# Kernel tuning notes

Hardware: AMD Instinct MI355X
Metric: run time of the kernel (lower is better)

## Reference

```python
"""One layer of a hybrid streaming-encoder trunk with parallel head groups (Hymba-style).

Inputs:
  x : (BATCH, SEQ, D_MODEL) float32 residual stream
  c : (BATCH, D_MODEL) float32 per-sequence conditioning vector
  per-layer parameters stacked on a leading DEPTH axis
Output:
  (BATCH, SEQ, D_MODEL) float32

Layer l:
  (shift1, scale1, gate1, shift2, scale2, gate2) = silu(c) @ W_ada + b_ada
  h = RMSNorm(x) * (1 + scale1) + shift1
  z = h @ W_in  -> columns partitioned into [q | k | v | forget logits | conv GLU input]
  head group A (forgetting attention): per-head QK-RMSNorm, logits q.k/sqrt(d) + F[t] - F[s],
      F = cumsum(log sigmoid(w_f.x + b_f)), frame-causal mask, swept in 128-query blocks
  head group B (Conformer conv module): GLU -> causal depthwise conv (width 31)
      -> LayerNorm over channels -> swish
  each group output RMS-normalised with a learned per-channel gain (beta), concatenated,
  projected once by W_out (which also serves as the conv module's final pointwise projection)
  x = x + gate1 * out
  h = RMSNorm(x) * (1 + scale2) + shift2
  x = x + gate2 * (relu(h @ W1) ** 2 @ W2)
"""
import jax, jax.numpy as jnp
from jax import lax

D_MODEL = 1024
BATCH = 2
SEQ = 16384
DEPTH = 1

CHUNK = 64
Q_BLOCK = 2 * CHUNK
ATTN_WIDTH = D_MODEL // 2
CONV_WIDTH = D_MODEL - ATTN_WIDTH
HEAD_DIM = 64
N_HEADS = ATTN_WIDTH // HEAD_DIM
CONV_KERNEL = 31
D_FF = 4 * D_MODEL
IN_WIDTH = 3 * ATTN_WIDTH + N_HEADS + 2 * CONV_WIDTH
EPS = 1e-6


def _rmsnorm(x, g):
    xf = x.astype(jnp.float32)
    y = xf * lax.rsqrt(jnp.mean(xf * xf, axis=-1, keepdims=True) + EPS)
    return (y * g.astype(jnp.float32)).astype(x.dtype)


def _layernorm(x, g, b):
    xf = x.astype(jnp.float32)
    mu = jnp.mean(xf, axis=-1, keepdims=True)
    var = jnp.mean(jnp.square(xf - mu), axis=-1, keepdims=True)
    y = (xf - mu) * lax.rsqrt(var + EPS)
    return (y * g.astype(jnp.float32) + b.astype(jnp.float32)).astype(x.dtype)


def _fox_attention(q, k, v, log_f):
    """Forgetting attention. q,k,v: (B,S,H,Dh); log_f: (B,S,H) float32. Returns (B,S,H*Dh)."""
    B, S, H, Dh = q.shape
    nb = S // Q_BLOCK
    F = jnp.cumsum(log_f, axis=1).transpose(0, 2, 1)
    qh = q.transpose(0, 2, 1, 3)
    kh = k.transpose(0, 2, 1, 3)
    vh = v.transpose(0, 2, 1, 3)
    q_blocks = qh.reshape(B, H, nb, Q_BLOCK, Dh).transpose(2, 0, 1, 3, 4)
    F_blocks = F.reshape(B, H, nb, Q_BLOCK).transpose(2, 0, 1, 3)
    k_pos = jnp.arange(S)
    scale = HEAD_DIM ** -0.5

    def block(args):
        qb, Fb, i = args
        logits = jnp.einsum('bhqd,bhkd->bhqk', qb, kh).astype(jnp.float32) * scale
        logits = logits + Fb[..., None] - F[:, :, None, :]
        q_pos = i * Q_BLOCK + jnp.arange(Q_BLOCK)
        mask = k_pos[None, :] <= q_pos[:, None]
        logits = jnp.where(mask[None, None], logits, -jnp.inf)
        p = jax.nn.softmax(logits, axis=-1)
        return jnp.einsum('bhqk,bhkd->bhqd', p.astype(vh.dtype), vh)

    out = lax.map(block, (q_blocks, F_blocks, jnp.arange(nb)))
    return out.transpose(1, 0, 3, 2, 4).reshape(B, S, H * Dh)


def _causal_depthwise_conv(u, w, b):
    """u: (B,S,C); w: (K,C); b: (C,). Left-padded depthwise convolution over positions."""
    K, C = w.shape
    u_pad = jnp.pad(u, ((0, 0), (K - 1, 0), (0, 0)))
    y = lax.conv_general_dilated(u_pad, w[:, None, :], window_strides=(1,), padding='VALID',
                                 dimension_numbers=('NWC', 'WIO', 'NWC'),
                                 feature_group_count=C)
    return y + b


def setup_inputs(seed: int = 0) -> dict:
    key = jax.random.key(seed)
    ks = jax.random.split(key, 20)
    f32 = jnp.float32
    L, D, A, Cw, H = DEPTH, D_MODEL, ATTN_WIDTH, CONV_WIDTH, N_HEADS
    nrm = lambda k, shape, s: jax.random.normal(k, shape, f32) * s
    return {
        "x": jax.random.normal(ks[0], (BATCH, SEQ, D), f32),
        "c": jax.random.normal(ks[1], (BATCH, D), f32),
        "w_ada": nrm(ks[2], (L, D, 6 * D), 0.5 * D ** -0.5),
        "b_ada": nrm(ks[3], (L, 6 * D), 0.02),
        "norm1_g": 1.0 + nrm(ks[4], (L, D), 0.02),
        "w_in": nrm(ks[5], (L, D, IN_WIDTH), D ** -0.5),
        "q_norm_g": 1.0 + nrm(ks[6], (L, HEAD_DIM), 0.02),
        "k_norm_g": 1.0 + nrm(ks[7], (L, HEAD_DIM), 0.02),
        "b_f": jax.random.uniform(ks[8], (L, H), f32, minval=1.0, maxval=6.0),
        "conv_w": nrm(ks[9], (L, CONV_KERNEL, Cw), CONV_KERNEL ** -0.5),
        "conv_b": nrm(ks[10], (L, Cw), 0.02),
        "conv_ln_g": 1.0 + nrm(ks[11], (L, Cw), 0.02),
        "conv_ln_b": nrm(ks[12], (L, Cw), 0.02),
        "beta_attn": 1.0 + nrm(ks[13], (L, A), 0.02),
        "beta_conv": 1.0 + nrm(ks[14], (L, Cw), 0.02),
        "w_out": nrm(ks[15], (L, D, D), D ** -0.5),
        "norm2_g": 1.0 + nrm(ks[16], (L, D), 0.02),
        "w_ff1": nrm(ks[17], (L, D, D_FF), D ** -0.5),
        "w_ff2": nrm(ks[18], (L, D_FF, D), D_FF ** -0.5),
    }


def reference(x, c, w_ada, b_ada, norm1_g, w_in, q_norm_g, k_norm_g, b_f, conv_w, conv_b,
              conv_ln_g, conv_ln_b, beta_attn, beta_conv, w_out, norm2_g, w_ff1, w_ff2):
    B, S, D = x.shape
    A, H = ATTN_WIDTH, N_HEADS
    split_pts = [A, 2 * A, 3 * A, 3 * A + H]
    for l in range(DEPTH):
        mod = jax.nn.silu(c) @ w_ada[l] + b_ada[l]
        sh1, sc1, g1, sh2, sc2, g2 = [m[:, None, :] for m in jnp.split(mod, 6, axis=-1)]

        h = _rmsnorm(x, norm1_g[l]) * (1 + sc1) + sh1
        z = h @ w_in[l]
        q, k, v, fg, conv_in = jnp.split(z, split_pts, axis=-1)

        q = _rmsnorm(q.reshape(B, S, H, HEAD_DIM), q_norm_g[l])
        k = _rmsnorm(k.reshape(B, S, H, HEAD_DIM), k_norm_g[l])
        v = v.reshape(B, S, H, HEAD_DIM)
        log_f = jax.nn.log_sigmoid(fg.astype(jnp.float32) + b_f[l].astype(jnp.float32))
        attn = _fox_attention(q, k, v, log_f)

        a_lin, a_gate = jnp.split(conv_in, 2, axis=-1)
        u = a_lin * jax.nn.sigmoid(a_gate)
        u = _causal_depthwise_conv(u, conv_w[l], conv_b[l])
        u = jax.nn.silu(_layernorm(u, conv_ln_g[l], conv_ln_b[l]))

        merged = jnp.concatenate([_rmsnorm(attn, beta_attn[l]), _rmsnorm(u, beta_conv[l])], axis=-1)
        x = x + g1 * (merged @ w_out[l])

        h = _rmsnorm(x, norm2_g[l]) * (1 + sc2) + sh2
        x = x + g2 * (jnp.square(jax.nn.relu(h @ w_ff1[l])) @ w_ff2[l])
    return x
```

## Files before the change

### kernel.hip

```cpp
#include <hip/hip_runtime.h>
#include <hip/hip_cooperative_groups.h>
#include <cstdio>
#include <cstdint>
namespace pg8 {
#define PG8_LAS __attribute__((address_space(3)))
typedef unsigned short bf16_t;
typedef short bf16x8 __attribute__((ext_vector_type(8)));
typedef float f32x4 __attribute__((ext_vector_type(4)));
typedef unsigned u32x4 __attribute__((ext_vector_type(4)));
constexpr int BM = 256, BK = 64, HALF = 128, HTB = HALF * BK * 2  , STAGE_BYTES = 8 * HTB, NXCD = 8, WGM = 8;

__host__ __device__ __forceinline__ int lds_byte(int r, int c) { const int st = (r >> 4) * 2 + (c >> 5), rr = r & 15, cc = c & 31, ob = rr * 64 + cc * 2; return st * 1024 + (ob ^ (((ob >> 9) & 1) << 5)); }
__host__ __device__ __forceinline__ void stage_rc(int b, int& R, int& C) { const int st = b / 1024, sb = b % 1024, swz = sb ^ (((sb >> 9) & 1) << 5); R = (st >> 1) * 16 + swz / 64; C = (st & 1) * 32 + (swz % 64) / 2; }
__host__ __device__ __forceinline__ int perm32(int rho) { const int n = rho >> 4, i = rho & 15; return 8 * (i >> 2) + 4 * n + (i & 3); }

struct Unit { int pm, pn; };
struct Gemm { const bf16_t* A; const bf16_t* Bt; int M, N, K; };

struct StaticOrder {
    int nM, nN, nwg, G, c;
    __host__ __device__ void init(int M, int N, int G_, int c_) { nM = M / BM; nN = N / BM; nwg = nM * nN; G = G_; c = c_; }
    __host__ __device__ bool next(int i, Unit& u) const {
        const long L = (long)i * G + c; if (L >= nwg) return false;
        int wgid = (int)L; { const int q = nwg / NXCD, r = nwg % NXCD, xcd = wgid % NXCD, off = wgid / NXCD; wgid = (xcd < r ? xcd * (q + 1) : r * (q + 1) + (xcd - r) * q) + off; }
// ... 398 lines not shown
    GAPB(o[1]=__builtin_amdgcn_mfma_f32_32x32x16_bf16(PAF(3),VFR(7),o[1],0,0,0), C1,12,GL,P1,12); \
    }while(0)
  int t=1;
  #undef CMASK
  #define CMASK(P0,P1,t) do{}while(0)
  for(;t+5<NT;t+=2){
    STEP(pB0,pB1,pA0,pA1,t,true,true,true);     WAIT_BAR(2); RESC(); ROT();
    STEP(pA0,pA1,pB0,pB1,t+1,true,true,true);   WAIT_BAR(2); RESC(); ROT();
  }
  #undef CMASK
  #define CMASK(P0,P1,t) do{int jb_=(t)-(NT-4); if(jb_>=0)cmask(P0,P1,jb_,qrel,hi);}while(0)
  #define ENDW(tt) do{ if((tt)+3<NT){WAIT_BAR(2);} else if((tt)+2<NT){WAIT_BAR(1);} else {WAIT_BAR(0);} }while(0)
  for(;t+1<NT;t+=2){
    STEP(pB0,pB1,pA0,pA1,t,(t+3<NT),(t+1<NT),(t+1<NT));       ENDW(t);   RESC(); ROT();
    STEP(pA0,pA1,pB0,pB1,t+1,(t+4<NT),(t+2<NT),(t+2<NT));     ENDW(t+1); RESC(); ROT();
  }
  STEP(pB0,pB1,pA0,pA1,NT-1,false,false,false); RESC();
  { float sacc=pB0[0]+pB0[1]; _Pragma("unroll") for(int r=2;r<16;++r)sacc+=pB0[r]; _Pragma("unroll") for(int r=0;r<16;++r)sacc+=pB1[r]; l_reg+=sacc;
    pw0=(u32x4){PKW(pB0,0),PKW(pB0,2),PKW(pB0,4),PKW(pB0,6)};pw1=(u32x4){PKW(pB0,8),PKW(pB0,10),PKW(pB0,12),PKW(pB0,14)};pw2=(u32x4){PKW(pB1,0),PKW(pB1,2),PKW(pB1,4),PKW(pB1,6)};pw3=(u32x4){PKW(pB1,8),PKW(pB1,10),PKW(pB1,12),PKW(pB1,14)};
    SBAR(); pv(o,vb0+sl_cur,PAF(0),PAF(1),PAF(2),PAF(3)); }
  #undef PKW
  #undef PAF
  #undef VFR
  #undef PIN
  #undef MX3
  #undef GAPA
  #undef GAPB
  #undef EX
  #undef VRD
  #undef KRD
  #undef STEP
  #undef ENDW
  {auto rr=__builtin_amdgcn_permlane32_swap(__float_as_uint(l_reg),__float_as_uint(l_reg),false,false);l_reg=__uint_as_float(rr[0])+__uint_as_float(rr[1]);}
  if(hi==0)wsf[32+r32]=l_reg;asm volatile("s_waitcnt lgkmcnt(0)":::"memory");
  float rli[16];
  #pragma unroll
  for(int r=0;r<16;++r)rli[r]=__builtin_amdgcn_rcpf(wsf[32+crow(r,hi)]);
  bf16*Ow=O+(rowbase+q0+wid*QBLK)*DM+h*D;
  { bf16*stg=(bf16*)(shm+LDS_OST)+wid*2048;
    #pragma unroll
    for(int r=0;r<16;++r){const int orow=crow(r,hi);
      #pragma unroll
      for(int d0=0;d0<2;++d0)stg[orow*64+d0*32+r32]=__float2bfloat16(o[d0][r]*rli[r]);}
    asm volatile("s_waitcnt lgkmcnt(0)":::"memory");
    #pragma unroll
    for(int i=0;i<4;++i){const int row=i*8+(lane>>3),ch=lane&7; const u32x4 v=*(const u32x4*)(stg+row*64+ch*8); ATTN_STORE16(Ow+(long)row*DM+ch*8,v);} }
  asm volatile("s_waitcnt lgkmcnt(0)\n\ts_barrier":::"memory");
  #undef DMA_K
  #undef DMA_V
  #undef CMASK
  #undef START
  #undef RESC
  #undef ROT
  #undef CINIT
}
constexpr int ATTN_LDS_BYTES=LDS_TOTAL;
struct AttnTensors { const bf16* Q; const bf16* K; const bf16* V; bf16* O; };
constexpr float SKIP_LOG2=80.f;
__device__ __forceinline__ void f2_prepass(char*lds,const float*LOGFseq,float*F2g,int*t0row){
  typedef __attribute__((address_space(3))) float* ldsf_ptr; typedef __attribute__((address_space(3))) double* ldsd_ptr;
  int tid_=threadIdx.x; asm volatile("":"+v"(tid_)); const int tid=tid_; const f32x4_t*src=(const f32x4_t*)(LOGFseq+tid*32);
  f32x4_t v[8];
  #pragma unroll
  for(int k=0;k<8;++k)v[k]=src[k];
  double tot=0.0;
  #pragma unroll
  for(int k=0;k<8;++k){tot+=(double)v[k][0];tot+=(double)v[k][1];tot+=(double)v[k][2];tot+=(double)v[k][3];}
  const ldsd_ptr sc=(ldsd_ptr)((__attribute__((address_space(3))) char*)lds);
  sc[tid]=tot; __syncthreads();
  for(int off=1;off<512;off<<=1){ const double a=(tid>=off)?sc[tid-off]:0.0; __syncthreads(); sc[tid]+=a; __syncthreads(); }
  double run=sc[tid]-tot;
  const ldsf_ptr Fall=(ldsf_ptr)((__attribute__((address_space(3))) char*)lds+LDS_F); const ldsf_ptr Fw=Fall+tid*32;
  #pragma unroll
  for(int k=0;k<8;++k){ f32x4_t o4;
    run+=(double)v[k][0];o4[0]=(float)(run*1.4426950408889634);run+=(double)v[k][1];o4[1]=(float)(run*1.4426950408889634);
    run+=(double)v[k][2];o4[2]=(float)(run*1.4426950408889634);run+=(double)v[k][3];o4[3]=(float)(run*1.4426950408889634);
    *(__attribute__((address_space(3))) f32x4_t*)(Fw+4*k)=o4; *(f32x4_t*)(F2g+tid*32+4*k)=o4; }
  __syncthreads();
  if(tid<NQB){ const int qb=tid; const float ref=Fall[256*qb]+SKIP_LOG2; int lo=0,hi=4*qb;
    while(lo<hi){ const int mid=(lo+hi)>>1; if(Fall[64*mid+63]<=ref)hi=mid; else lo=mid+1; }
    t0row[qb]=lo&~1; }
  __syncthreads();
}
template<int THRL=8> __device__ __forceinline__ void attn_phase(char*lds,const AttnTensors&T,const float*F2g,const int*t0tab,unsigned*qctr,volatile __attribute__((address_space(3))) unsigned*bc){
  typedef __attribute__((address_space(3))) float* ldsf_ptr;
  for(;;){
    int tid_=threadIdx.x; asm volatile("":"+v"(tid_)); const int tid=tid_;
    if(tid==0)bc[0]=__hip_atomic_fetch_add(qctr,1u,__ATOMIC_RELAXED,__HIP_MEMORY_SCOPE_AGENT);
    __syncthreads();
    const int idx=__builtin_amdgcn_readfirstlane((int)bc[0]);
    if(idx>=BATCH*NHEAD*NQB)break;
    const int qb=NQB-1-idx/(BATCH*NHEAD),bh=idx%(BATCH*NHEAD);
    const int ts=__builtin_amdgcn_readfirstlane(t0tab[bh*NQB+qb]);
    const ldsf_ptr Fall=(ldsf_ptr)((__attribute__((address_space(3))) char*)lds+LDS_F); const float*Fg=F2g+(size_t)bh*SEQ;
    for(int i=64*ts+4*tid;i<256*(qb+1);i+=2048)*(__attribute__((address_space(3))) f32x4_t*)(Fall+i)=*(const f32x4_t*)(Fg+i);
    __syncthreads();
    attn_unit<THRL>(bh/NHEAD,bh%NHEAD,qb,ts,T.Q,T.K,T.V,T.O,lds);
  }
}
#undef SBAR
#undef WAIT_BAR
}
namespace cg = cooperative_groups;
constexpr int NWAVES = 8;
constexpr int BATCH = 2, T = 16384, D = 1024, H = 8, HD = 64, FF = 4096, AW = 512, CWD = 512, CK = 31;
constexpr int M = BATCH * T;
constexpr int NIN = 2560;
constexpr int W_IN_LD = 3 * AW + H + 2 * CWD;
constexpr float EPS = 1e-6f;
constexpr size_t MiB = 1u << 20;
constexpr size_t WS_CTL = 0, CTL_ZERO_BYTES = 65536;
constexpr int CW_QCTR = 64, CW_BAR = 4096;
constexpr size_t WS_F2 = 27 * MiB, WS_T0 = 28 * MiB;
constexpr size_t WS_GQK = 1 * MiB + 65536;
constexpr size_t WS_MOD = 1 * MiB;
constexpr size_t WS_WIN = 2 * MiB, WS_WO = 8 * MiB, WS_W1 = 10 * MiB, WS_W2 = 18 * MiB;
constexpr size_t WS_LOGF = 26 * MiB;
constexpr size_t WS_QO = 32 * MiB, WS_K = 64 * MiB, WS_V = 96 * MiB, WS_U = 128 * MiB;
constexpr size_t WS_MG = 160 * MiB;
constexpr size_t WS_H = 32 * MiB;
constexpr size_t WS_XN = 288 * MiB;
constexpr size_t WS_END = 352 * MiB;
constexpr int RING_OFF = 0, RING_BYTES = 131072;
constexpr int MISC_OFF = 149504;
constexpr int LDS_BYTES = 150016;
static_assert(attn_body::ATTN_LDS_BYTES <= MISC_OFF && CW_BAR * 4 + 3456 * 4 <= (int)CTL_ZERO_BYTES && pg8::STAGE_BYTES <= LDS_BYTES, "LDS map");

#define GAS __attribute__((address_space(1)))
#define LAS __attribute__((address_space(3)))
typedef unsigned short bf16;
typedef unsigned v4u __attribute__((ext_vector_type(4)));
typedef float f32x4 __attribute__((ext_vector_type(4)));
#define LDS_WAIT() asm volatile("s_waitcnt lgkmcnt(0)" ::: "memory")
__device__ __forceinline__ unsigned f2bf(float f) { unsigned u = __builtin_bit_cast(unsigned, f); return (u + 0x7fffu + ((u >> 16) & 1u)) >> 16; }
__device__ __forceinline__ unsigned pk2(float lo, float hi) { return f2bf(lo) | (f2bf(hi) << 16); }
__device__ __forceinline__ float bflo(unsigned w) { return __builtin_bit_cast(float, w << 16); }
__device__ __forceinline__ float bfhi(unsigned w) { return __builtin_bit_cast(float, w & 0xffff0000u); }

#define RLX_AGENT __ATOMIC_RELAXED, __HIP_MEMORY_SCOPE_AGENT
#define XB_TMO      128
#define XB_XCNT(j)  (256  + 64 * (j))
#define XB_XSUB(j)  (1280 + 64 * (j))
#define XB_XGEN(j)  (2304 + 64 * (j))
#define XB_TOP      3328
#define XB_TOPGEN   3392
#define XCD_BAR_WORDS 3456
#define XB_SPIN_CAP (1u << 18)

__device__ __forceinline__ unsigned xb_ld(unsigned* p)              { return __hip_atomic_load(p, __ATOMIC_RELAXED, __HIP_MEMORY_SCOPE_AGENT); }
__device__ __forceinline__ unsigned xb_add(unsigned* p, unsigned v) { return __hip_atomic_fetch_add(p, v, __ATOMIC_RELAXED, __HIP_MEMORY_SCOPE_AGENT); }
__device__ __forceinline__ unsigned xb_xcc_id() { return (unsigned)__builtin_amdgcn_s_getreg((3 << 11) | 20) & 0xFu; }
#define XB_SPIN(cond, bar) do { unsigned _sp = 0; while (cond) { __builtin_amdgcn_s_sleep(1); \
    if ((++_sp & 255u) == 0u) { if (xb_ld(&(bar)[XB_TMO])) break; if (_sp > XB_SPIN_CAP) { atomicAdd(&(bar)[XB_TMO], 1u); break; } } } } while (0)

struct XcdBarrier {
    unsigned* bar; unsigned x;
    volatile LAS unsigned* st;
};

__device__ __forceinline__ XcdBarrier xcd_barrier_post(unsigned* bar, volatile LAS unsigned* st) {
    XcdBarrier b; b.bar = bar; b.x = xb_xcc_id(); b.st = st;
    if (threadIdx.x == 0) (void)xb_add(&bar[XB_XCNT(b.x)], 1u);
    return b;
}
__device__ __forceinline__ void xcd_barrier_complete(unsigned* bar, unsigned x, unsigned& nloc, unsigned& nx) {
    const unsigned G = gridDim.x * gridDim.y * gridDim.z;
    unsigned sum, cnt, mine, sp = 0u;
    for (;;) {
        sum = 0u; cnt = 0u; mine = 0u;
#pragma unroll
        for (unsigned j = 0; j < 16; ++j) { const unsigned c = xb_ld(&bar[XB_XCNT(j)]); sum += c; cnt += (c > 0u) ? 1u : 0u; mine = (j == x) ? c : mine; }
        if (sum == G) break;
        __builtin_amdgcn_s_sleep(1);
        if ((++sp & 255u) == 0u) { if (xb_ld(&bar[XB_TMO])) break; if (sp > XB_SPIN_CAP) { atomicAdd(&bar[XB_TMO], 1u); break; } }
    }
    nloc = mine > 0u ? mine : 1u; nx = cnt > 0u ? cnt : 1u;
}

__device__ __forceinline__ void xcd_barrier(const XcdBarrier& b) {
    asm volatile("s_waitcnt vmcnt(0)" ::: "memory");
    __syncthreads();
    if (threadIdx.x == 0) {
        unsigned* bar = b.bar;
        __builtin_amdgcn_s_waitcnt(0);
        unsigned nloc = b.st[0], nx = b.st[1];
        if (nloc == 0u) { xcd_barrier_complete(bar, b.x, nloc, nx); b.st[0] = nloc; b.st[1] = nx; }
        const unsigned old = xb_add(&bar[XB_XSUB(b.x)], 1u);
        const unsigned gen = old / nloc;
        if (old + 1u == (gen + 1u) * nloc) {
            __builtin_amdgcn_fence(__ATOMIC_RELEASE, "agent");
            asm volatile("s_waitcnt vmcnt(0)" ::: "memory");
            const unsigned og = xb_add(&bar[XB_TOP], 1u);
            const unsigned tg = og / nx;
            if (og + 1u == (tg + 1u) * nx) xb_add(&bar[XB_TOPGEN], 1u);
            else XB_SPIN(xb_ld(&bar[XB_TOPGEN]) == tg, bar);
            __builtin_amdgcn_fence(__ATOMIC_ACQUIRE, "agent");
            xb_add(&bar[XB_XGEN(b.x)], 1u);
            asm volatile("s_waitcnt vmcnt(0)" ::: "memory");
        } else {
            XB_SPIN(xb_ld(&bar[XB_XGEN(b.x)]) == gen, bar);
            __builtin_amdgcn_fence(__ATOMIC_ACQUIRE, "agent");
            asm volatile("s_waitcnt vmcnt(0)" ::: "memory");
        }
    }
    __syncthreads();
}

struct Frame {
    LAS unsigned char* lds;
    int tid, lane, wave, vcu, G;
};
__device__ __forceinline__ float wave_sum(float v) {
#pragma unroll
    for (int o = 1; o < 64; o <<= 1) v += __shfl_xor(v, o);
    return v;
}
__device__ __forceinline__ void p0_transpose_blk(const float* W, int ldw, int k0, int src0, bf16* WT, int K, int dst0, LAS float* scr, int lane) {
#pragma unroll 8
    for (int i = 0; i < 32; ++i) { const int kk = 2 * i + (lane >> 5); scr[kk * 33 + (lane & 31)] = W[(size_t)(k0 + kk) * ldw + src0 + (lane & 31)]; }
    LDS_WAIT(); asm volatile("" ::: "memory");
    const int c = lane & 7;
#pragma unroll
    for (int j = 0; j < 4; ++j) { const int n = (lane >> 3) + 8 * j; const LAS float* s = scr + (8 * c) * 33 + n;
        v4u o; o.x = pk2(s[0 * 33], s[1 * 33]); o.y = pk2(s[2 * 33], s[3 * 33]); o.z = pk2(s[4 * 33], s[5 * 33]); o.w = pk2(s[6 * 33], s[7 * 33]);
        *(GAS v4u*)(WT + (size_t)(dst0 + n) * K + k0 + 8 * c) = o; }
    LDS_WAIT(); asm volatile("" ::: "memory");
}
__device__ __forceinline__ void p0a_phase(Frame& F, const float* w_in, const float* w_out, const float* w1, const float* w2, const float* c, const float* w_ada, const float* b_ada,
                                          bf16* Win_t, bf16* Wo_t, bf16* W1_t, bf16* W2_t, float* mod) {
    LAS float* scr = (LAS float*)(F.lds + RING_OFF + F.wave * 16384);
    const int gw = F.vcu * NWAVES + F.wave, NGW = F.G * NWAVES;
    constexpr int I_ADA = 6 * D / 16;
    constexpr int I_IN = (D / 64) * (NIN / 32), I_O = (D / 64) * (D / 32), I_1 = (D / 64) * (FF / 32), I_2 = (FF / 64) * (D / 32);
    constexpr int NITEMS = I_ADA + I_IN + I_O + I_1 + I_2;
    for (int it = gw; it < NITEMS; it += NGW) {
        int r = it;
        if (r < I_ADA) {
            const int kq = F.lane >> 4, n = r * 16 + (F.lane & 15); float a0 = 0.f, a1 = 0.f;
#pragma unroll 8
            for (int k = kq * 256; k < kq * 256 + 256; ++k) { const float w = w_ada[(size_t)k * (6 * D) + n]; const float c0 = c[k], c1 = c[D + k];
                a0 += (c0 / (1.0f + __expf(-c0))) * w; a1 += (c1 / (1.0f + __expf(-c1))) * w; }
            a0 += __shfl_xor(a0, 16); a0 += __shfl_xor(a0, 32); a1 += __shfl_xor(a1, 16); a1 += __shfl_xor(a1, 32);
            if (F.lane < 16) { const float bb = b_ada[n]; mod[n] = a0 + bb; mod[6 * D + n] = a1 + bb; }
            continue; } r -= I_ADA;
        if (r < I_IN) { const int kb = r / (NIN / 32), nb = r % (NIN / 32); int src;
            if (nb < 48) { const int tile = nb >> 3, wb = nb & 7; src = tile * 256 + (wb & 3) * 64 + (wb >> 2) * 32; }
            else { const int cb = nb - 48, ct = cb >> 3, wb = cb & 7; src = 3 * AW + H + (wb >> 2) * CWD + ct * 128 + 32 * (wb & 3); }
            p0_transpose_blk(w_in, W_IN_LD, 64 * kb, src, Win_t, D, 32 * nb, scr, F.lane); continue; } r -= I_IN;
        if (r < I_O) { p0_transpose_blk(w_out, D, 64 * (r / (D / 32)), 32 * (r % (D / 32)), Wo_t, D, 32 * (r % (D / 32)), scr, F.lane); continue; } r -= I_O;
        if (r < I_1) { p0_transpose_blk(w1, FF, 64 * (r / (FF / 32)), 32 * (r % (FF / 32)), W1_t, D, 32 * (r % (FF / 32)), scr, F.lane); continue; } r -= I_1;
        p0_transpose_blk(w2, D, 64 * (r / (D / 32)), 32 * (r % (D / 32)), W2_t, FF, 32 * (r % (D / 32)), scr, F.lane);
    }
}
template <bool FG>
__device__ __forceinline__ void norm_rows_phase(Frame& F, const float* xin, const float* g, const float* sh, const float* sc  , bf16* XN,
                                                const float* w_in, const float* b_f, float* logf) {
    const int gw = F.vcu * NWAVES + F.wave, NGW = F.G * NWAVES;
    LAS float* wf = (LAS float*)(F.lds + RING_OFF);
    if (FG) {
        for (int k = F.tid; k < D; k += NWAVES * 64) { const f32x4* s = (const f32x4*)(w_in + (size_t)k * W_IN_LD + 3 * AW);
            *(LAS f32x4*)(wf + k * 8) = s[0]; *(LAS f32x4*)(wf + k * 8 + 4) = s[1]; }
        __syncthreads();
    }
#pragma unroll 1
    for (int b = 0; b < BATCH; ++b) {
        f32x4 av[4], sv[4];
#pragma unroll
        for (int j = 0; j < 4; ++j) { const int c0 = 4 * F.lane + 256 * j; const f32x4 gg = *(const f32x4*)(g + c0), s1 = *(const f32x4*)(sc + (size_t)b * 6 * D + c0);
            av[j] = gg * (s1 + 1.0f); sv[j] = *(const f32x4*)(sh + (size_t)b * 6 * D + c0); }
#pragma unroll 1
        for (int t = gw; t < T; t += NGW) {
            const int m = b * T + t;
            const GAS f32x4* xr = (const GAS f32x4*)(xin + (size_t)m * D) + F.lane;
            f32x4 v[4]; float s = 0.f;
#pragma unroll
            for (int j = 0; j < 4; ++j) { v[j] = xr[64 * j]; s += (v[j].x * v[j].x + v[j].y * v[j].y) + (v[j].z * v[j].z + v[j].w * v[j].w); }
            const float r = 1.0f / sqrtf(wave_sum(s) * (1.f / D) + EPS);
#pragma unroll
            for (int j = 0; j < 4; ++j) v[j] = v[j] * r * av[j] + sv[j];
            GAS unsigned long long* o8 = (GAS unsigned long long*)(XN + (size_t)m * D) + F.lane;
#pragma unroll
            for (int j = 0; j < 4; ++j) o8[64 * j] = (unsigned long long)pk2(v[j].x, v[j].y) | ((unsigned long long)pk2(v[j].z, v[j].w) << 32);
            if (FG) {
                float p[8];
#pragma unroll
                for (int h = 0; h < 8; ++h) p[h] = 0.f;
#pragma unroll
                for (int j = 0; j < 4; ++j)
#pragma unroll
                    for (int e = 0; e < 4; ++e) { const LAS float* wp = wf + (4 * F.lane + 256 * j + e) * 8; const f32x4 w0 = *(const LAS f32x4*)wp, w1 = *(const LAS f32x4*)(wp + 4); const float hv = v[j][e];
                        p[0] += hv * w0[0]; p[1] += hv * w0[1]; p[2] += hv * w0[2]; p[3] += hv * w0[3]; p[4] += hv * w1[0]; p[5] += hv * w1[1]; p[6] += hv * w1[2]; p[7] += hv * w1[3]; }
                float z = 0.f;
#pragma unroll
                for (int h = 0; h < 8; ++h) { const float q = wave_sum(p[h]); z = (F.lane == h) ? q : z; }
                if (F.lane < 8) { z += b_f[F.lane]; const float ls = fminf(z, 0.f) - log1pf(expf(-fabsf(z))); logf[(size_t)(b * 8 + F.lane) * T + t] = ls; }
            }
        }
    }
}
__device__ __forceinline__ void p2b_phase(Frame& F, const bf16* U, const bf16* AO, const float* conv_w, const float* conv_b, const float* ln_g, const float* ln_b,
                                          const float* beta_a, const float* beta_c, bf16* MG) {
    LAS float* ybuf = (LAS float*)(F.lds + RING_OFF);
    const int c = F.tid;
    float w[CK];
#pragma unroll
    for (int j = 0; j < CK; ++j) w[j] = conv_w[j * CWD + c];
    const float cb = conv_b[c];
#pragma unroll 1
    for (int tile = F.vcu; tile < M / 32; tile += F.G) {
        const int r0 = tile * 32, tb = r0 % T;
        float win[62];
#pragma unroll
        for (int i = 0; i < 62; ++i) { const bool ok = (tb - 30 + i) >= 0; const unsigned short raw = ok ? U[(size_t)(r0 - 30 + i) * CWD + c] : (unsigned short)0; win[i] = __builtin_bit_cast(float, (unsigned)raw << 16); }
#pragma unroll
        for (int o = 0; o < 32; ++o) { float a = cb;
#pragma unroll
            for (int j = 0; j < CK; ++j) a = fmaf(w[j], win[o + j], a);
            ybuf[o * CWD + c] = a; }
        __syncthreads();
#pragma unroll 1
        for (int rr = 0; rr < 4; ++rr) {
            const int row = F.wave * 4 + rr; const size_t m = (size_t)r0 + row; const int c8 = F.lane * 8;
            f32x4 y0 = *(const LAS f32x4*)(ybuf + row * CWD + c8), y1 = *(const LAS f32x4*)(ybuf + row * CWD + c8 + 4);
            const float mu = wave_sum((y0[0] + y0[1]) + (y0[2] + y0[3]) + (y1[0] + y1[1]) + (y1[2] + y1[3])) * (1.f / CWD);
            y0 = y0 - mu; y1 = y1 - mu;
            const float var = wave_sum((y0[0] * y0[0] + y0[1] * y0[1]) + (y0[2] * y0[2] + y0[3] * y0[3]) + (y1[0] * y1[0] + y1[1] * y1[1]) + (y1[2] * y1[2] + y1[3] * y1[3])) * (1.f / CWD);
            const float rstd = 1.0f / sqrtf(var + EPS);
            y0 = y0 * rstd * *(const f32x4*)(ln_g + c8) + *(const f32x4*)(ln_b + c8); y1 = y1 * rstd * *(const f32x4*)(ln_g + c8 + 4) + *(const f32x4*)(ln_b + c8 + 4);
            float ss = 0.f;
#pragma unroll
            for (int e = 0; e < 4; ++e) { y0[e] = y0[e] / (1.0f + __expf(-y0[e])); y1[e] = y1[e] / (1.0f + __expf(-y1[e])); ss += y0[e] * y0[e] + y1[e] * y1[e]; }
            const float rc = 1.0f / sqrtf(wave_sum(ss) * (1.f / CWD) + EPS);
            y0 = y0 * rc * *(const f32x4*)(beta_c + c8); y1 = y1 * rc * *(const f32x4*)(beta_c + c8 + 4);
            v4u ou; ou.x = pk2(y0[0], y0[1]); ou.y = pk2(y0[2], y0[3]); ou.z = pk2(y1[0], y1[1]); ou.w = pk2(y1[2], y1[3]);
            *(GAS v4u*)(MG + m * D + AW + c8) = ou;
            const v4u aw = *(const GAS v4u*)(AO + m * AW + c8);
            f32x4 a0 = {bflo(aw.x), bfhi(aw.x), bflo(aw.y), bfhi(aw.y)}, a1 = {bflo(aw.z), bfhi(aw.z), bflo(aw.w), bfhi(aw.w)};
            const float sa = wave_sum((a0[0] * a0[0] + a0[1] * a0[1]) + (a0[2] * a0[2] + a0[3] * a0[3]) + (a1[0] * a1[0] + a1[1] * a1[1]) + (a1[2] * a1[2] + a1[3] * a1[3]));
            const float ra = 1.0f / sqrtf(sa * (1.f / AW) + EPS);
            a0 = a0 * ra * *(const f32x4*)(beta_a + c8); a1 = a1 * ra * *(const f32x4*)(beta_a + c8 + 4);
            v4u oa; oa.x = pk2(a0[0], a0[1]); oa.y = pk2(a0[2], a0[3]); oa.z = pk2(a1[0], a1[1]); oa.w = pk2(a1[2], a1[3]);
            *(GAS v4u*)(MG + m * D + c8) = oa;
        }
        __syncthreads();
    }
}

struct Args { const float* in[19]; float* out; unsigned char* ws; };
#ifndef PH_MASK
#define PH_MASK 0xFFFF
#endif
__global__ void __launch_bounds__(NWAVES * 64, 2) fwd_megakernel(Args args) {
    extern __shared__ __attribute__((aligned(16))) unsigned char lds[];
    cg::grid_group grid = cg::this_grid();
    Frame F;
#define MKFRAME() do { int t_ = threadIdx.x; asm volatile("" : "+v"(t_)); F.lds = (LAS unsigned char*)lds; F.tid = t_; F.lane = F.tid & 63; F.wave = __builtin_amdgcn_readfirstlane(F.tid >> 6); \
        F.G = gridDim.x; const int bx = blockIdx.x; F.vcu = (F.G % 8 == 0) ? (bx % 8) * (F.G / 8) + bx / 8 : bx; } while (0)
    MKFRAME();
    unsigned char* ws = args.ws;
    for (int u = F.tid; u < 128; u += NWAVES * 64) ((LAS unsigned*)(F.lds + MISC_OFF))[u] = 0u;
    __syncthreads();
    unsigned* ctl = (unsigned*)(ws + WS_CTL);
    volatile LAS unsigned* MISC = (volatile LAS unsigned*)((LAS unsigned char*)lds + MISC_OFF);
    const XcdBarrier bar = xcd_barrier_post(ctl + CW_BAR, MISC + 8);
#define GRID_BAR() xcd_barrier(bar)
    const float *x = args.in[0], *cvec = args.in[1], *w_ada = args.in[2], *b_ada = args.in[3], *norm1_g = args.in[4], *w_in = args.in[5], *q_norm_g = args.in[6], *k_norm_g = args.in[7],
                *b_f = args.in[8], *conv_w = args.in[9], *conv_b = args.in[10], *conv_ln_g = args.in[11], *conv_ln_b = args.in[12], *beta_attn = args.in[13], *beta_conv = args.in[14],
                *w_out = args.in[15], *norm2_g = args.in[16], *w_ff1 = args.in[17], *w_ff2 = args.in[18];
    float* out = args.out;
    float* mod = (float*)(ws + WS_MOD); float* logf = (float*)(ws + WS_LOGF); float* gqk = (float*)(ws + WS_GQK);
    bf16 *Win_t = (bf16*)(ws + WS_WIN), *Wo_t = (bf16*)(ws + WS_WO), *W1_t = (bf16*)(ws + WS_W1), *W2_t = (bf16*)(ws + WS_W2);
    bf16 *QO = (bf16*)(ws + WS_QO), *KB = (bf16*)(ws + WS_K), *VB = (bf16*)(ws + WS_V), *UB = (bf16*)(ws + WS_U), *MG = (bf16*)(ws + WS_MG), *HB = (bf16*)(ws + WS_H), *XN = (bf16*)(ws + WS_XN);

    p0a_phase(F, w_in, w_out, w_ff1, w_ff2, cvec, w_ada, b_ada, Win_t, Wo_t, W1_t, W2_t, mod);
    if (blockIdx.x == 0 && F.tid < 128) gqk[F.tid] = F.tid < 64 ? q_norm_g[F.tid] : k_norm_g[F.tid - 64];
    grid.sync();
    MKFRAME();
    norm_rows_phase<true>(F, x, norm1_g, mod, mod + D, XN, w_in, b_f, logf);
    GRID_BAR();
    if (blockIdx.x < BATCH * H) attn_body::f2_prepass((char*)lds + RING_OFF, logf + (size_t)blockIdx.x * T, (float*)(ws + WS_F2) + (size_t)blockIdx.x * T, (int*)(ws + WS_T0) + blockIdx.x * 64);
    {
        pg8::Gemm g{XN, Win_t, M, NIN, D}; pg8::StaticOrder S; S.init(M, NIN, F.G, (int)blockIdx.x);
        pg8::EpiIn E{QO, (size_t)(WS_K - WS_QO) / 2, UB, gqk, attn_body::C2, EPS};
        pg8::gemm_phase<pg8::EpiIn, pg8::StaticOrder, PG8_ALIGN, PG8_SP2>(F.lds + RING_OFF, g, S, E);
    }
    GRID_BAR();
    {
        const attn_body::AttnTensors AT{(const attn_body::bf16*)QO, (const attn_body::bf16*)KB, (const attn_body::bf16*)VB, (attn_body::bf16*)QO};
        attn_body::attn_phase<8>((char*)lds + RING_OFF, AT, (const float*)(ws + WS_F2), (const int*)(ws + WS_T0), ctl + CW_QCTR, MISC);
    }
    GRID_BAR();
    MKFRAME();
    p2b_phase(F, UB, QO, conv_w, conv_b, conv_ln_g, conv_ln_b, beta_attn, beta_conv, MG);
    GRID_BAR();
    {
        pg8::Gemm g{MG, Wo_t, M, D, D}; pg8::StaticOrder S; S.init(M, D, F.G, (int)blockIdx.x);
        pg8::EpiRes E{x, out, mod + 2 * D, 6 * D, T, D};
        pg8::gemm_phase<pg8::EpiRes, pg8::StaticOrder, PG8_ALIGN, PG8_SP2>(F.lds + RING_OFF, g, S, E);
    }
    GRID_BAR();
    MKFRAME();
    norm_rows_phase<false>(F, out, norm2_g, mod + 3 * D, mod + 4 * D, XN, nullptr, nullptr, nullptr);
    GRID_BAR();
    {
        pg8::Gemm g{XN, W1_t, M, FF, D}; pg8::StaticOrder S; S.init(M, FF, F.G, (int)blockIdx.x);
        pg8::EpiRelu2 E{HB, FF};
        pg8::gemm_phase<pg8::EpiRelu2, pg8::StaticOrder, PG8_ALIGN, PG8_SP2>(F.lds + RING_OFF, g, S, E);
    }
    GRID_BAR();
    {
        pg8::Gemm g{HB, W2_t, M, D, FF}; pg8::StaticOrder S; S.init(M, D, F.G, (int)blockIdx.x);
        pg8::EpiRes E{out, out, mod + 5 * D, 6 * D, T, D};
        pg8::gemm_phase<pg8::EpiRes, pg8::StaticOrder, PG8_ALIGN, PG8_SP2>(F.lds + RING_OFF, g, S, E);
    }
}

extern "C" void kernel_launch(void* const* d_in, const int* in_sizes, int n_in, void* d_out, int out_size, void* d_ws, size_t ws_size, hipStream_t stream) {
    static int grid = 0;
    if (grid == 0) {
        if (n_in != 19 || in_sizes[0] != M * D || out_size != M * D || ws_size < WS_END) { fprintf(stderr, "kernel_launch: unexpected shapes (n_in %d, in0 %d, out %d, ws %zu); nothing launched\n", n_in, n_in > 0 ? in_sizes[0] : -1, out_size, ws_size); grid = -1; return; }
        int dev = 0, cus = 0, per_cu = 0;
        if (hipGetDevice(&dev) != hipSuccess || hipDeviceGetAttribute(&cus, hipDeviceAttributeMultiprocessorCount, dev) != hipSuccess) { grid = -1; return; }
        if (hipFuncSetAttribute((const void*)fwd_megakernel, hipFuncAttributeMaxDynamicSharedMemorySize, LDS_BYTES) != hipSuccess) { fprintf(stderr, "kernel_launch: hipFuncSetAttribute failed\n"); grid = -1; return; }
        if (hipOccupancyMaxActiveBlocksPerMultiprocessor(&per_cu, (const void*)fwd_megakernel, NWAVES * 64, LDS_BYTES) != hipSuccess || per_cu < 1) { fprintf(stderr, "kernel_launch: occupancy query reports %d blocks per CU\n", per_cu); (void)hipGetLastError(); grid = -1; return; }
        grid = cus * per_cu;
    }
    if (grid < 0) return;
    if (hipMemsetAsync((char*)d_ws + WS_CTL, 0, CTL_ZERO_BYTES, stream) != hipSuccess) { fprintf(stderr, "kernel_launch: hipMemsetAsync failed\n"); return; }
    Args a{};
    for (int i = 0; i < 19; ++i) a.in[i] = (const float*)d_in[i];
    a.out = (float*)d_out; a.ws = (unsigned char*)d_ws;
    void* params[] = {&a};
    const hipError_t le = hipLaunchCooperativeKernel((const void*)fwd_megakernel, dim3(grid), dim3(NWAVES * 64), params, LDS_BYTES, stream);
    if (le != hipSuccess) fprintf(stderr, "kernel_launch: cooperative launch failed: %s (grid %d)\n", hipGetErrorString(le), grid);
}
```

Before: 1.322 ms.

## Overlap conv module tiles with attention via shared work queue

The causal depthwise conv, LayerNorm and swish tiles are moved into the attention phase's dynamic work queue, so blocks pick up conv tiles after the attention blocks run out and the attention tail is filled. The later phase now only RMS-normalises the attention output. Other changes: the adaLN projection is computed from precomputed silu(c) held in LDS and moved to the end of the weight-transpose work list, the forget-gate weights are laid out per head in LDS, and the next row of x is prefetched in the norm pass. Conv tiles share LDS with the attention path and the queue counter, which adds coupling between the two paths.

```diff
diff --git a/kernel.hip b/kernel.hip
--- a/kernel.hip
+++ b/kernel.hip
@@ -504,14 +504,16 @@
     t0row[qb]=lo&~1; }
   __syncthreads();
 }
-template<int THRL=8> __device__ __forceinline__ void attn_phase(char*lds,const AttnTensors&T,const float*F2g,const int*t0tab,unsigned*qctr,volatile __attribute__((address_space(3))) unsigned*bc){
+constexpr int N_EXTRA=BATCH*SEQ/32;
+template<int THRL=8,class Extra> __device__ __forceinline__ void attn_phase(char*lds,const AttnTensors&T,const float*F2g,const int*t0tab,unsigned*qctr,volatile __attribute__((address_space(3))) unsigned*bc,const Extra&extra){
   typedef __attribute__((address_space(3))) float* ldsf_ptr;
   for(;;){
     int tid_=threadIdx.x; asm volatile("":"+v"(tid_)); const int tid=tid_;
     if(tid==0)bc[0]=__hip_atomic_fetch_add(qctr,1u,__ATOMIC_RELAXED,__HIP_MEMORY_SCOPE_AGENT);
     __syncthreads();
     const int idx=__builtin_amdgcn_readfirstlane((int)bc[0]);
-    if(idx>=BATCH*NHEAD*NQB)break;
+    if(idx>=BATCH*NHEAD*NQB+N_EXTRA)break;
+    if(idx>=BATCH*NHEAD*NQB){ extra(idx-BATCH*NHEAD*NQB); continue; }
     const int qb=NQB-1-idx/(BATCH*NHEAD),bh=idx%(BATCH*NHEAD);
     const int ts=__builtin_amdgcn_readfirstlane(t0tab[bh*NQB+qb]);
     const ldsf_ptr Fall=(ldsf_ptr)((__attribute__((address_space(3))) char*)lds+LDS_F); const float*Fg=F2g+(size_t)bh*SEQ;
@@ -651,27 +653,29 @@
 __device__ __forceinline__ void p0a_phase(Frame& F, const float* w_in, const float* w_out, const float* w1, const float* w2, const float* c, const float* w_ada, const float* b_ada,
                                           bf16* Win_t, bf16* Wo_t, bf16* W1_t, bf16* W2_t, float* mod) {
     LAS float* scr = (LAS float*)(F.lds + RING_OFF + F.wave * 16384);
+    LAS float* sl = (LAS float*)(F.lds + RING_OFF + 8 * 16384);
+    for (int i = F.tid; i < BATCH * D; i += NWAVES * 64) { const float cv = c[i]; sl[i] = cv / (1.0f + __expf(-cv)); }
+    __syncthreads();
     const int gw = F.vcu * NWAVES + F.wave, NGW = F.G * NWAVES;
-    constexpr int I_ADA = 6 * D / 16;
+    constexpr int I_ADA = 6 * D / 8;
     constexpr int I_IN = (D / 64) * (NIN / 32), I_O = (D / 64) * (D / 32), I_1 = (D / 64) * (FF / 32), I_2 = (FF / 64) * (D / 32);
-    constexpr int NITEMS = I_ADA + I_IN + I_O + I_1 + I_2;
+    constexpr int NITEMS = I_IN + I_O + I_1 + I_2 + I_ADA;
     for (int it = gw; it < NITEMS; it += NGW) {
         int r = it;
-        if (r < I_ADA) {
-            const int kq = F.lane >> 4, n = r * 16 + (F.lane & 15); float a0 = 0.f, a1 = 0.f;
-#pragma unroll 8
-            for (int k = kq * 256; k < kq * 256 + 256; ++k) { const float w = w_ada[(size_t)k * (6 * D) + n]; const float c0 = c[k], c1 = c[D + k];
-                a0 += (c0 / (1.0f + __expf(-c0))) * w; a1 += (c1 / (1.0f + __expf(-c1))) * w; }
-            a0 += __shfl_xor(a0, 16); a0 += __shfl_xor(a0, 32); a1 += __shfl_xor(a1, 16); a1 += __shfl_xor(a1, 32);
-            if (F.lane < 16) { const float bb = b_ada[n]; mod[n] = a0 + bb; mod[6 * D + n] = a1 + bb; }
-            continue; } r -= I_ADA;
         if (r < I_IN) { const int kb = r / (NIN / 32), nb = r % (NIN / 32); int src;
             if (nb < 48) { const int tile = nb >> 3, wb = nb & 7; src = tile * 256 + (wb & 3) * 64 + (wb >> 2) * 32; }
             else { const int cb = nb - 48, ct = cb >> 3, wb = cb & 7; src = 3 * AW + H + (wb >> 2) * CWD + ct * 128 + 32 * (wb & 3); }
             p0_transpose_blk(w_in, W_IN_LD, 64 * kb, src, Win_t, D, 32 * nb, scr, F.lane); continue; } r -= I_IN;
         if (r < I_O) { p0_transpose_blk(w_out, D, 64 * (r / (D / 32)), 32 * (r % (D / 32)), Wo_t, D, 32 * (r % (D / 32)), scr, F.lane); continue; } r -= I_O;
         if (r < I_1) { p0_transpose_blk(w1, FF, 64 * (r / (FF / 32)), 32 * (r % (FF / 32)), W1_t, D, 32 * (r % (FF / 32)), scr, F.lane); continue; } r -= I_1;
-        p0_transpose_blk(w2, D, 64 * (r / (D / 32)), 32 * (r % (D / 32)), W2_t, FF, 32 * (r % (D / 32)), scr, F.lane);
+        if (r < I_2) { p0_transpose_blk(w2, D, 64 * (r / (D / 32)), 32 * (r % (D / 32)), W2_t, FF, 32 * (r % (D / 32)), scr, F.lane); continue; } r -= I_2;
+        {
+            const int ke = F.lane >> 3, n = r * 8 + (F.lane & 7); float a0 = 0.f, a1 = 0.f;
+#pragma unroll 16
+            for (int k = ke * 128; k < ke * 128 + 128; ++k) { const float w = w_ada[(size_t)k * (6 * D) + n]; a0 += sl[k] * w; a1 += sl[D + k] * w; }
+            a0 += __shfl_xor(a0, 8); a0 += __shfl_xor(a0, 16); a0 += __shfl_xor(a0, 32); a1 += __shfl_xor(a1, 8); a1 += __shfl_xor(a1, 16); a1 += __shfl_xor(a1, 32);
+            if (F.lane < 8) { const float bb = b_ada[n]; mod[n] = a0 + bb; mod[6 * D + n] = a1 + bb; }
+        }
     }
 }
 template <bool FG>
@@ -680,8 +684,8 @@
     const int gw = F.vcu * NWAVES + F.wave, NGW = F.G * NWAVES;
     LAS float* wf = (LAS float*)(F.lds + RING_OFF);
     if (FG) {
-        for (int k = F.tid; k < D; k += NWAVES * 64) { const f32x4* s = (const f32x4*)(w_in + (size_t)k * W_IN_LD + 3 * AW);
-            *(LAS f32x4*)(wf + k * 8) = s[0]; *(LAS f32x4*)(wf + k * 8 + 4) = s[1]; }
+        for (int k = F.tid; k < D; k += NWAVES * 64) { const f32x4* s = (const f32x4*)(w_in + (size_t)k * W_IN_LD + 3 * AW); const f32x4 a = s[0], b = s[1];
+            wf[0 * D + k] = a[0]; wf[1 * D + k] = a[1]; wf[2 * D + k] = a[2]; wf[3 * D + k] = a[3]; wf[4 * D + k] = b[0]; wf[5 * D + k] = b[1]; wf[6 * D + k] = b[2]; wf[7 * D + k] = b[3]; }
         __syncthreads();
     }
 #pragma unroll 1
@@ -690,13 +694,21 @@
 #pragma unroll
         for (int j = 0; j < 4; ++j) { const int c0 = 4 * F.lane + 256 * j; const f32x4 gg = *(const f32x4*)(g + c0), s1 = *(const f32x4*)(sc + (size_t)b * 6 * D + c0);
             av[j] = gg * (s1 + 1.0f); sv[j] = *(const f32x4*)(sh + (size_t)b * 6 * D + c0); }
+        f32x4 nv[4];
+        if (gw < T) { const GAS f32x4* xr = (const GAS f32x4*)(xin + (size_t)(b * T + gw) * D) + F.lane;
+#pragma unroll
+            for (int j = 0; j < 4; ++j) nv[j] = xr[64 * j]; }
 #pragma unroll 1
         for (int t = gw; t < T; t += NGW) {
             const int m = b * T + t;
-            const GAS f32x4* xr = (const GAS f32x4*)(xin + (size_t)m * D) + F.lane;
             f32x4 v[4]; float s = 0.f;
 #pragma unroll
-            for (int j = 0; j < 4; ++j) { v[j] = xr[64 * j]; s += (v[j].x * v[j].x + v[j].y * v[j].y) + (v[j].z * v[j].z + v[j].w * v[j].w); }
+            for (int j = 0; j < 4; ++j) v[j] = nv[j];
+            if (t + NGW < T) { const GAS f32x4* xr = (const GAS f32x4*)(xin + (size_t)(m + NGW) * D) + F.lane;
+#pragma unroll
+                for (int j = 0; j < 4; ++j) nv[j] = xr[64 * j]; }
+#pragma unroll
+            for (int j = 0; j < 4; ++j) s += (v[j].x * v[j].x + v[j].y * v[j].y) + (v[j].z * v[j].z + v[j].w * v[j].w);
             const float r = 1.0f / sqrtf(wave_sum(s) * (1.f / D) + EPS);
 #pragma unroll
             for (int j = 0; j < 4; ++j) v[j] = v[j] * r * av[j] + sv[j];
@@ -704,67 +716,68 @@
 #pragma unroll
             for (int j = 0; j < 4; ++j) o8[64 * j] = (unsigned long long)pk2(v[j].x, v[j].y) | ((unsigned long long)pk2(v[j].z, v[j].w) << 32);
             if (FG) {
-                float p[8];
-#pragma unroll
-                for (int h = 0; h < 8; ++h) p[h] = 0.f;
-#pragma unroll
-                for (int j = 0; j < 4; ++j)
-#pragma unroll
-                    for (int e = 0; e < 4; ++e) { const LAS float* wp = wf + (4 * F.lane + 256 * j + e) * 8; const f32x4 w0 = *(const LAS f32x4*)wp, w1 = *(const LAS f32x4*)(wp + 4); const float hv = v[j][e];
-                        p[0] += hv * w0[0]; p[1] += hv * w0[1]; p[2] += hv * w0[2]; p[3] += hv * w0[3]; p[4] += hv * w1[0]; p[5] += hv * w1[1]; p[6] += hv * w1[2]; p[7] += hv * w1[3]; }
                 float z = 0.f;
 #pragma unroll
-                for (int h = 0; h < 8; ++h) { const float q = wave_sum(p[h]); z = (F.lane == h) ? q : z; }
+                for (int h = 0; h < 8; ++h) { float p = 0.f;
+#pragma unroll
+                    for (int j = 0; j < 4; ++j) { const f32x4 w4 = *(const LAS f32x4*)(wf + h * D + 4 * F.lane + 256 * j); p += (v[j][0] * w4[0] + v[j][1] * w4[1]) + (v[j][2] * w4[2] + v[j][3] * w4[3]); }
+                    const float q = wave_sum(p); z = (F.lane == h) ? q : z; }
                 if (F.lane < 8) { z += b_f[F.lane]; const float ls = fminf(z, 0.f) - log1pf(expf(-fabsf(z))); logf[(size_t)(b * 8 + F.lane) * T + t] = ls; }
             }
         }
     }
 }
-__device__ __forceinline__ void p2b_phase(Frame& F, const bf16* U, const bf16* AO, const float* conv_w, const float* conv_b, const float* ln_g, const float* ln_b,
-                                          const float* beta_a, const float* beta_c, bf16* MG) {
-    LAS float* ybuf = (LAS float*)(F.lds + RING_OFF);
-    const int c = F.tid;
+struct ConvArgs { const bf16* U; const float *conv_w, *conv_b, *ln_g, *ln_b, *beta_c; bf16* MG; };
+__device__ __forceinline__ void conv_tile(LAS unsigned char* ldsb, const ConvArgs& A, int tile) {
+    int t_ = threadIdx.x; asm volatile("" : "+v"(t_)); const int c = t_, lane = c & 63, wave = __builtin_amdgcn_readfirstlane(c >> 6);
+    LAS float* ybuf = (LAS float*)(ldsb + RING_OFF);
     float w[CK];
 #pragma unroll
-    for (int j = 0; j < CK; ++j) w[j] = conv_w[j * CWD + c];
-    const float cb = conv_b[c];
-#pragma unroll 1
-    for (int tile = F.vcu; tile < M / 32; tile += F.G) {
-        const int r0 = tile * 32, tb = r0 % T;
-        float win[62];
-#pragma unroll
-        for (int i = 0; i < 62; ++i) { const bool ok = (tb - 30 + i) >= 0; const unsigned short raw = ok ? U[(size_t)(r0 - 30 + i) * CWD + c] : (unsigned short)0; win[i] = __builtin_bit_cast(float, (unsigned)raw << 16); }
-#pragma unroll
-        for (int o = 0; o < 32; ++o) { float a = cb;
-#pragma unroll
-            for (int j = 0; j < CK; ++j) a = fmaf(w[j], win[o + j], a);
-            ybuf[o * CWD + c] = a; }
-        __syncthreads();
-#pragma unroll 1
-        for (int rr = 0; rr < 4; ++rr) {
-            const int row = F.wave * 4 + rr; const size_t m = (size_t)r0 + row; const int c8 = F.lane * 8;
-            f32x4 y0 = *(const LAS f32x4*)(ybuf + row * CWD + c8), y1 = *(const LAS f32x4*)(ybuf + row * CWD + c8 + 4);
-            const float mu = wave_sum((y0[0] + y0[1]) + (y0[2] + y0[3]) + (y1[0] + y1[1]) + (y1[2] + y1[3])) * (1.f / CWD);
-            y0 = y0 - mu; y1 = y1 - mu;
-            const float var = wave_sum((y0[0] * y0[0] + y0[1] * y0[1]) + (y0[2] * y0[2] + y0[3] * y0[3]) + (y1[0] * y1[0] + y1[1] * y1[1]) + (y1[2] * y1[2] + y1[3] * y1[3])) * (1.f / CWD);
-            const float rstd = 1.0f / sqrtf(var + EPS);
-            y0 = y0 * rstd * *(const f32x4*)(ln_g + c8) + *(const f32x4*)(ln_b + c8); y1 = y1 * rstd * *(const f32x4*)(ln_g + c8 + 4) + *(const f32x4*)(ln_b + c8 + 4);
-            float ss = 0.f;
-#pragma unroll
-            for (int e = 0; e < 4; ++e) { y0[e] = y0[e] / (1.0f + __expf(-y0[e])); y1[e] = y1[e] / (1.0f + __expf(-y1[e])); ss += y0[e] * y0[e] + y1[e] * y1[e]; }
-            const float rc = 1.0f / sqrtf(wave_sum(ss) * (1.f / CWD) + EPS);
-            y0 = y0 * rc * *(const f32x4*)(beta_c + c8); y1 = y1 * rc * *(const f32x4*)(beta_c + c8 + 4);
-            v4u ou; ou.x = pk2(y0[0], y0[1]); ou.y = pk2(y0[2], y0[3]); ou.z = pk2(y1[0], y1[1]); ou.w = pk2(y1[2], y1[3]);
-            *(GAS v4u*)(MG + m * D + AW + c8) = ou;
-            const v4u aw = *(const GAS v4u*)(AO + m * AW + c8);
-            f32x4 a0 = {bflo(aw.x), bfhi(aw.x), bflo(aw.y), bfhi(aw.y)}, a1 = {bflo(aw.z), bfhi(aw.z), bflo(aw.w), bfhi(aw.w)};
-            const float sa = wave_sum((a0[0] * a0[0] + a0[1] * a0[1]) + (a0[2] * a0[2] + a0[3] * a0[3]) + (a1[0] * a1[0] + a1[1] * a1[1]) + (a1[2] * a1[2] + a1[3] * a1[3]));
-            const float ra = 1.0f / sqrtf(sa * (1.f / AW) + EPS);
-            a0 = a0 * ra * *(const f32x4*)(beta_a + c8); a1 = a1 * ra * *(const f32x4*)(beta_a + c8 + 4);
-            v4u oa; oa.x = pk2(a0[0], a0[1]); oa.y = pk2(a0[2], a0[3]); oa.z = pk2(a1[0], a1[1]); oa.w = pk2(a1[2], a1[3]);
-            *(GAS v4u*)(MG + m * D + c8) = oa;
-        }
-        __syncthreads();
+    for (int j = 0; j < CK; ++j) w[j] = A.conv_w[j * CWD + c];
+    const float cb = A.conv_b[c];
+    const int r0 = tile * 32, tb = r0 % T;
+    float win[62];
+#pragma unroll
+    for (int i = 0; i < 62; ++i) { const bool ok = (tb - 30 + i) >= 0; const unsigned short raw = ok ? A.U[(size_t)(r0 - 30 + i) * CWD + c] : (unsigned short)0; win[i] = __builtin_bit_cast(float, (unsigned)raw << 16); }
+#pragma unroll
+    for (int o = 0; o < 32; ++o) { float a = cb;
+#pragma unroll
+        for (int j = 0; j < CK; ++j) a = fmaf(w[j], win[o + j], a);
+        ybuf[o * CWD + c] = a; }
+    __syncthreads();
+    const int c8 = lane * 8;
+    const f32x4 lg0 = *(const f32x4*)(A.ln_g + c8), lg1 = *(const f32x4*)(A.ln_g + c8 + 4), lb0 = *(const f32x4*)(A.ln_b + c8), lb1 = *(const f32x4*)(A.ln_b + c8 + 4), bc0 = *(const f32x4*)(A.beta_c + c8), bc1 = *(const f32x4*)(A.beta_c + c8 + 4);
+#pragma unroll
+    for (int rr = 0; rr < 4; ++rr) {
+        const int row = wave * 4 + rr; const size_t m = (size_t)r0 + row;
+        f32x4 y0 = *(const LAS f32x4*)(ybuf + row * CWD + c8), y1 = *(const LAS f32x4*)(ybuf + row * CWD + c8 + 4);
+        const float mu = wave_sum((y0[0] + y0[1]) + (y0[2] + y0[3]) + (y1[0] + y1[1]) + (y1[2] + y1[3])) * (1.f / CWD);
+        y0 = y0 - mu; y1 = y1 - mu;
+        const float var = wave_sum((y0[0] * y0[0] + y0[1] * y0[1]) + (y0[2] * y0[2] + y0[3] * y0[3]) + (y1[0] * y1[0] + y1[1] * y1[1]) + (y1[2] * y1[2] + y1[3] * y1[3])) * (1.f / CWD);
+        const float rstd = 1.0f / sqrtf(var + EPS);
+        y0 = y0 * rstd * lg0 + lb0; y1 = y1 * rstd * lg1 + lb1;
+        float ss = 0.f;
+#pragma unroll
+        for (int e = 0; e < 4; ++e) { y0[e] = y0[e] * __builtin_amdgcn_rcpf(1.0f + __builtin_amdgcn_exp2f(-1.4426950408889634f * y0[e])); y1[e] = y1[e] * __builtin_amdgcn_rcpf(1.0f + __builtin_amdgcn_exp2f(-1.4426950408889634f * y1[e])); ss += y0[e] * y0[e] + y1[e] * y1[e]; }
+        const float rc = 1.0f / sqrtf(wave_sum(ss) * (1.f / CWD) + EPS);
+        y0 = y0 * rc * bc0; y1 = y1 * rc * bc1;
+        v4u ou; ou.x = pk2(y0[0], y0[1]); ou.y = pk2(y0[2], y0[3]); ou.z = pk2(y1[0], y1[1]); ou.w = pk2(y1[2], y1[3]);
+        *(GAS v4u*)(A.MG + m * D + AW + c8) = ou;
+    }
+    __syncthreads();
+}
+__device__ __forceinline__ void p2b_phase(Frame& F, const bf16* AO, const float* beta_a, bf16* MG) {
+    const int gw = F.vcu * NWAVES + F.wave, NGW = F.G * NWAVES, c8 = F.lane * 8;
+    const f32x4 b0 = *(const f32x4*)(beta_a + c8), b1 = *(const f32x4*)(beta_a + c8 + 4);
+#pragma unroll 4
+    for (int m = gw; m < M; m += NGW) {
+        const v4u aw = *(const GAS v4u*)(AO + (size_t)m * AW + c8);
+        f32x4 a0 = {bflo(aw.x), bfhi(aw.x), bflo(aw.y), bfhi(aw.y)}, a1 = {bflo(aw.z), bfhi(aw.z), bflo(aw.w), bfhi(aw.w)};
+        const float sa = wave_sum((a0[0] * a0[0] + a0[1] * a0[1]) + (a0[2] * a0[2] + a0[3] * a0[3]) + (a1[0] * a1[0] + a1[1] * a1[1]) + (a1[2] * a1[2] + a1[3] * a1[3]));
+        const float ra = 1.0f / sqrtf(sa * (1.f / AW) + EPS);
+        a0 = a0 * ra * b0; a1 = a1 * ra * b1;
+        v4u oa; oa.x = pk2(a0[0], a0[1]); oa.y = pk2(a0[2], a0[3]); oa.z = pk2(a1[0], a1[1]); oa.w = pk2(a1[2], a1[3]);
+        *(GAS v4u*)(MG + (size_t)m * D + c8) = oa;
     }
 }
 
@@ -809,11 +822,12 @@
     GRID_BAR();
     {
         const attn_body::AttnTensors AT{(const attn_body::bf16*)QO, (const attn_body::bf16*)KB, (const attn_body::bf16*)VB, (attn_body::bf16*)QO};
-        attn_body::attn_phase<8>((char*)lds + RING_OFF, AT, (const float*)(ws + WS_F2), (const int*)(ws + WS_T0), ctl + CW_QCTR, MISC);
+        const ConvArgs CA{UB, conv_w, conv_b, conv_ln_g, conv_ln_b, beta_conv, MG};
+        attn_body::attn_phase<8>((char*)lds + RING_OFF, AT, (const float*)(ws + WS_F2), (const int*)(ws + WS_T0), ctl + CW_QCTR, MISC, [&](int tile) { conv_tile((LAS unsigned char*)lds, CA, tile); });
     }
     GRID_BAR();
     MKFRAME();
-    p2b_phase(F, UB, QO, conv_w, conv_b, conv_ln_g, conv_ln_b, beta_attn, beta_conv, MG);
+    p2b_phase(F, QO, beta_attn, MG);
     GRID_BAR();
     {
         pg8::Gemm g{MG, Wo_t, M, D, D}; pg8::StaticOrder S; S.init(M, D, F.G, (int)blockIdx.x);
```

After: 1.179 ms. 1.12x faster.
